# Kernel tuning notes

Hardware: AMD Instinct MI355X
Metric: run time of the kernel (lower is better)

Reference implementation:

```python
import math
import jax, jax.numpy as jnp
from jax import lax
import numpy as np

D_MODEL = 4096
BATCH = 32
SEQ = 256
DEPTH = 4
DEC_BATCH = 2
DEC_SEQ = 4096
PAST_LEN = 512

GRID_W = 64
HEAD_DIM = 128
ATTN_WIDTH = D_MODEL // 2
N_HEADS = ATTN_WIDTH // HEAD_DIM
N_KV_HEADS = N_HEADS // 4
KV_WIDTH = N_KV_HEADS * HEAD_DIM
SSM_WIDTH = D_MODEL // 4
SSM_GROUP = 16
N_SSM_GROUPS = SSM_WIDTH // SSM_GROUP
SSM_STATE = 64
FFT_WIDTH = D_MODEL // 4
N_FFT_GROUPS = 4
FFT_GROUP = FFT_WIDTH // N_FFT_GROUPS
MIX_WIDTH = ATTN_WIDTH + SSM_WIDTH + FFT_WIDTH
IN_SIZES = (ATTN_WIDTH, KV_WIDTH, KV_WIDTH, ATTN_WIDTH, SSM_WIDTH, SSM_WIDTH, FFT_WIDTH, FFT_WIDTH)
IN_WIDTH = 2 * ATTN_WIDTH + 2 * KV_WIDTH + 2 * SSM_WIDTH + 2 * FFT_WIDTH
Q_BLOCK = 128
ROPE_THETA = 10000.0
ROPE_PAIRS = HEAD_DIM // 4
NORM_EPS = 1e-6


def rms_norm(x, g):
    xf = x.astype(jnp.float32)
    y = xf * lax.rsqrt(jnp.mean(xf * xf, axis=-1, keepdims=True) + NORM_EPS)
    return (y * g.astype(jnp.float32)).astype(x.dtype)


def grid_angles(n_tokens):
    rows = n_tokens // GRID_W
    row = jnp.repeat(jnp.arange(rows, dtype=jnp.float32), GRID_W)
    col = jnp.tile(jnp.arange(GRID_W, dtype=jnp.float32), rows)
    inv = ROPE_THETA ** (-jnp.arange(ROPE_PAIRS, dtype=jnp.float32) / ROPE_PAIRS)
    return row[:, None] * inv[None, :], col[:, None] * inv[None, :]


def rope_1d(x, ang):
    r = ang.shape[-1]
    x1, x2 = x[..., :r], x[..., r:]
    cos = jnp.cos(ang)[None, :, None, :]
    sin = jnp.sin(ang)[None, :, None, :]
    return jnp.concatenate([x1 * cos - x2 * sin, x1 * sin + x2 * cos], axis=-1)


def axial_rope(x, row_ang, col_ang):
    half = HEAD_DIM // 2
    xf = x.astype(jnp.float32)
    out = jnp.concatenate([rope_1d(xf[..., :half], row_ang), rope_1d(xf[..., half:], col_ang)], axis=-1)
    return out.astype(x.dtype)


def blocked_attention(q, k, v):
    bsz, lq = q.shape[0], q.shape[1]
    nb = lq // Q_BLOCK
    grp = N_HEADS // N_KV_HEADS
    qb = q.reshape(bsz, nb, Q_BLOCK, N_KV_HEADS, grp, HEAD_DIM).transpose(1, 0, 2, 3, 4, 5)
    scale = HEAD_DIM ** -0.5

    def one_block(qblk):
        s = jnp.einsum('bqkgd,bskd->bkgqs', qblk, k, preferred_element_type=jnp.float32) * scale
        p = jax.nn.softmax(s, axis=-1)
        return jnp.einsum('bkgqs,bskd->bqkgd', p.astype(v.dtype), v)

    o = lax.map(one_block, qb)
    return o.transpose(1, 0, 2, 3, 4, 5).reshape(bsz, lq, N_HEADS * HEAD_DIM)


def zoh(lam_re, lam_im, log_step, b_re, b_im):
    lr = lam_re.astype(jnp.float32)
    li = lam_im.astype(jnp.float32)
    dt = jnp.exp(log_step.astype(jnp.float32))[:, None]
    mag = jnp.exp(lr * dt)
    ang = li * dt
    ab_re, ab_im = mag * jnp.cos(ang), mag * jnp.sin(ang)
    nr, ni = ab_re - 1.0, ab_im
    den = lr * lr + li * li
    f_re = (nr * lr + ni * li) / den
    f_im = (ni * lr - nr * li) / den
    br, bi = b_re.astype(jnp.float32), b_im.astype(jnp.float32)
    bb_re = f_re[..., None] * br - f_im[..., None] * bi
    bb_im = f_re[..., None] * bi + f_im[..., None] * br
    return ab_re, ab_im, bb_re, bb_im


def linrec_combine(e1, e2):
    a1r, a1i, b1r, b1i = e1
    a2r, a2i, b2r, b2i = e2
    return (a2r * a1r - a2i * a1i,
            a2r * a1i + a2i * a1r,
            a2r * b1r - a2i * b1i + b2r,
            a2r * b1i + a2i * b1r + b2i)


def ssm_direction(u, lam_re, lam_im, log_step, b_re, b_im, c_re, c_im, h0_re, h0_im, reverse):
    ab_re, ab_im, bb_re, bb_im = zoh(lam_re, lam_im, log_step, b_re, b_im)
    if reverse:
        u = jnp.flip(u, axis=1)
    bu_re = jnp.einsum('blgc,gpc->blgp', u, bb_re)
    bu_im = jnp.einsum('blgc,gpc->blgp', u, bb_im)
    a_re = jnp.broadcast_to(ab_re, bu_re.shape)
    a_im = jnp.broadcast_to(ab_im, bu_im.shape)
    cum_r, cum_i, s_r, s_i = lax.associative_scan(linrec_combine, (a_re, a_im, bu_re, bu_im), axis=1)
    h0r = h0_re.astype(jnp.float32)[:, None]
    h0i = h0_im.astype(jnp.float32)[:, None]
    h_r = cum_r * h0r - cum_i * h0i + s_r
    h_i = cum_r * h0i + cum_i * h0r + s_i
    y = (jnp.einsum('blgp,gcp->blgc', h_r, c_re.astype(jnp.float32))
         - jnp.einsum('blgp,gcp->blgc', h_i, c_im.astype(jnp.float32)))
    if reverse:
        y = jnp.flip(y, axis=1)
    return y, h_r[:, -1], h_i[:, -1]


def ssm_branch(u, p, h0):
    bsz, length = u.shape[0], u.shape[1]
    uf = u.astype(jnp.float32).reshape(bsz, length, N_SSM_GROUPS, SSM_GROUP)
    y_f, fr, fi = ssm_direction(uf, p['lam_re'][0], p['lam_im'][0], p['log_step'][0], p['b_re'][0], p['b_im'][0],
                                p['c_re'][0], p['c_im'][0], h0[0][0], h0[0][1], False)
    y_b, br, bi = ssm_direction(uf, p['lam_re'][1], p['lam_im'][1], p['log_step'][1], p['b_re'][1], p['b_im'][1],
                                p['c_re'][1], p['c_im'][1], h0[1][0], h0[1][1], True)
    y = ((y_f + y_b).reshape(bsz, length, SSM_WIDTH)
         + p['d_skip'].astype(jnp.float32) * uf.reshape(bsz, length, SSM_WIDTH))
    z = y.astype(u.dtype) @ p['w_glu']
    a, g = jnp.split(z, 2, axis=-1)
    return a * jax.nn.sigmoid(g), ((fr, fi), (br, bi))


def fourier_branch(f, w_fft):
    bsz, length = f.shape[0], f.shape[1]
    fg = f.astype(jnp.float32).reshape(bsz, length, N_FFT_GROUPS, FFT_GROUP)
    mixed = jnp.real(jnp.fft.fft2(fg, axes=(1, 3), norm='ortho'))
    return mixed.reshape(bsz, length, FFT_WIDTH).astype(f.dtype) @ w_fft


def modulated_input(x, cvec, p):
    mod = jax.nn.silu(cvec) @ p['w_mod'] + p['b_mod']
    shift, scale, gate = jnp.split(mod[:, None, :], 3, axis=-1)
    h = rms_norm(x, p['norm_g']) * (1 + scale) + shift
    return h @ p['w_in'], gate


def split_proj(proj):
    idx = np.cumsum(IN_SIZES)[:-1].tolist()
    return jnp.split(proj, idx, axis=-1)


def mixer_layer(x, cvec, p, ctx_k=None, ctx_v=None, h0=None, angles=None):
    bsz, length = x.shape[0], x.shape[1]
    proj, gate = modulated_input(x, cvec, p)
    q, k, v, g_attn, u, g_ssm, f, g_fft = split_proj(proj)
    q = rms_norm(q.reshape(bsz, length, N_HEADS, HEAD_DIM), p['q_norm'])
    k = rms_norm(k.reshape(bsz, length, N_KV_HEADS, HEAD_DIM), p['k_norm'])
    v = v.reshape(bsz, length, N_KV_HEADS, HEAD_DIM)
    if angles is None:
        keys, vals = k, v
        zeros = jnp.zeros((bsz, N_SSM_GROUPS, SSM_STATE), jnp.float32)
        h0 = ((zeros, zeros), (zeros, zeros))
    else:
        q = axial_rope(q, angles[0], angles[1])
        k = axial_rope(k, angles[0], angles[1])
        keys = jnp.concatenate([ctx_k.astype(k.dtype), k], axis=1)
        vals = jnp.concatenate([ctx_v.astype(v.dtype), v], axis=1)
    attn = blocked_attention(q, keys, vals) * jax.nn.silu(g_attn)
    ssm, finals = ssm_branch(u, p, h0)
    ssm = ssm * jax.nn.silu(g_ssm)
    four = fourier_branch(f, p['w_fft']) * jax.nn.silu(g_fft)
    out = jnp.concatenate([attn, ssm.astype(attn.dtype), four.astype(attn.dtype)], axis=-1) @ p['w_out']
    return x + gate * out, k, v, finals


def layer_params(l, norm_g, w_mod, b_mod, w_in, q_norm, k_norm, lam_re, lam_im, log_step,
                 b_re, b_im, c_re, c_im, d_skip, w_glu, w_fft, w_out):
    return dict(norm_g=norm_g[l], w_mod=w_mod[l], b_mod=b_mod[l], w_in=w_in[l],
                q_norm=q_norm[l], k_norm=k_norm[l], lam_re=lam_re[l], lam_im=lam_im[l],
                log_step=log_step[l], b_re=b_re[l], b_im=b_im[l], c_re=c_re[l], c_im=c_im[l],
                d_skip=d_skip[l], w_glu=w_glu[l], w_fft=w_fft[l], w_out=w_out[l])


def setup_inputs(seed: int = 0) -> dict:
    key = jax.random.key(seed)
    ks = jax.random.split(key, 32)
    f32 = jnp.float32

    def nrm(k, shape, s):
        return s * jax.random.normal(k, shape, f32)

    n_idx = jnp.arange(SSM_STATE, dtype=f32)
    ssm_shape = (DEPTH, 2, N_SSM_GROUPS, SSM_STATE)
    state_shape = (DEC_BATCH, DEPTH, N_SSM_GROUPS, SSM_STATE)
    kv_shape = (DEC_BATCH, DEPTH, PAST_LEN, N_KV_HEADS, HEAD_DIM)
    return {
        'x_prompt': nrm(ks[0], (BATCH, SEQ, D_MODEL), 1.0),
        'x_sample': nrm(ks[1], (DEC_BATCH, DEC_SEQ, D_MODEL), 1.0),
        'cache_k': nrm(ks[2], kv_shape, 1.0),
        'cache_v': nrm(ks[3], kv_shape, 1.0),
        'state_fwd_re': nrm(ks[4], state_shape, 0.5),
        'state_fwd_im': nrm(ks[5], state_shape, 0.5),
        'state_bwd_re': nrm(ks[6], state_shape, 0.5),
        'state_bwd_im': nrm(ks[7], state_shape, 0.5),
        'c': nrm(ks[8], (DEC_BATCH, D_MODEL), 1.0),
        'c_ctx': nrm(ks[9], (D_MODEL,), 1.0),
        'norm_g': 1.0 + nrm(ks[10], (DEPTH, D_MODEL), 0.02),
        'w_mod': nrm(ks[11], (DEPTH, D_MODEL, 3 * D_MODEL), 0.5 * D_MODEL ** -0.5),
        'b_mod': nrm(ks[12], (DEPTH, 3 * D_MODEL), 0.01),
        'w_in': nrm(ks[13], (DEPTH, D_MODEL, IN_WIDTH), D_MODEL ** -0.5),
        'q_norm': 1.0 + nrm(ks[14], (DEPTH, HEAD_DIM), 0.02),
        'k_norm': 1.0 + nrm(ks[15], (DEPTH, HEAD_DIM), 0.02),
        'lam_re': -0.5 + nrm(ks[16], ssm_shape, 0.01),
        'lam_im': math.pi * n_idx + nrm(ks[17], ssm_shape, 0.01),
        'log_step': jax.random.uniform(ks[18], (DEPTH, 2, N_SSM_GROUPS), f32,
                                       minval=math.log(1e-3), maxval=math.log(1e-1)),
        'b_re': nrm(ks[19], (DEPTH, 2, N_SSM_GROUPS, SSM_STATE, SSM_GROUP), (2 * SSM_GROUP) ** -0.5),
        'b_im': nrm(ks[20], (DEPTH, 2, N_SSM_GROUPS, SSM_STATE, SSM_GROUP), (2 * SSM_GROUP) ** -0.5),
        'c_re': nrm(ks[21], (DEPTH, 2, N_SSM_GROUPS, SSM_GROUP, SSM_STATE), (2 * SSM_STATE) ** -0.5),
# ... rest of the reference not shown
```

## Files before the change

### kernel.hip

```cpp
#include <hip/hip_runtime.h>
#include <cstdio>
#include <cstdint>

#ifndef MK_ONE_LAUNCH
#define MK_ONE_LAUNCH 1
#endif

#ifndef GEMM1_ALIGN
#define GEMM1_ALIGN true
#endif
#ifndef DUP_MASK
#define DUP_MASK 0
#endif
#define DUP(k) for (int rep_ = 0; rep_ < (((DUP_MASK) >> (k)) & 1) + 1; ++rep_)
#define LAS __attribute__((address_space(3)))
#define GAS __attribute__((address_space(1)))
typedef unsigned short bf16;
typedef unsigned v4u __attribute__((ext_vector_type(4)));
typedef unsigned v2u __attribute__((ext_vector_type(2)));
typedef float f32x4 __attribute__((ext_vector_type(4)));
typedef float f32x2 __attribute__((ext_vector_type(2)));
typedef short bf16x8 __attribute__((ext_vector_type(8)));
typedef short s16x4 __attribute__((ext_vector_type(4)));
typedef float f32x16 __attribute__((ext_vector_type(16)));
// ... 156 lines not shown
        cA = nA; cB = nB; nt = nnt; ++ui;
        if constexpr (ALIGN_EPI) { if (wr == 1) PG8_BAR; }
    }
    PG8_WAIT_V(0);
    if constexpr (!ALIGN_EPI) { if (wr == 0) PG8_BAR; }
    PG8_BAR;
#undef PG8_SA
#undef PG8_SB
#undef PG8_STAGE
#undef PG8_LDA
#undef PG8_LDB
#undef PG8_MMA
#undef PG8_WAIT_V
#undef PG8_WAIT_L
#undef PG8_BAR
#undef PG8_SCHED
}

struct EpiProj {
    static constexpr bool PERM = true;
    bf16* proj; bf16* a2;
    __device__ __forceinline__ void operator()(const f32x4 (&acc)[2][2][4][2], const Unit& u, int wr, int wc, int fr, int fq) const {
        const int pn = u.pn; const bool gate = (pn >= 12 && pn < 20) || (pn >= 24 && pn < 28) || (pn >= 32); const bool isu = (pn >= 20 && pn < 24);
        const int row0 = u.pm * BM + wr * 64 + fr, col0 = pn * BM + wc * 32 + 8 * fq;
#pragma unroll
        for (int ai = 0; ai < 2; ++ai)
#pragma unroll
            for (int m = 0; m < 4; ++m) { const int row = row0 + ai * HALF + m * 16;
#pragma unroll
                for (int bj = 0; bj < 2; ++bj) { f32x4 v0 = acc[ai][bj][m][0], v1 = acc[ai][bj][m][1];
                    if (gate) {
#pragma unroll
                        for (int j = 0; j < 4; ++j) { v0[j] = silu_f(v0[j]); v1[j] = silu_f(v1[j]); } }
                    v4u w; w.x = cvt_pk_bf16(v0[0], v0[1]); w.y = cvt_pk_bf16(v0[2], v0[3]); w.z = cvt_pk_bf16(v1[0], v1[1]); w.w = cvt_pk_bf16(v1[2], v1[3]);
                    const int col = col0 + bj * HALF;
                    bf16* dst;
                    if (isu) { const int g = (col - OFF_U) >> 4, c0 = col & 15; dst = a2 + ((size_t)(g * 1024 + (row >> 4)) * 512 + (row & 15) * 16 + c0); }
                    else dst = proj + (size_t)row * INW + col;
                    *(v4u*)dst = w; } }
    }
};
struct EpiBf16 {
    static constexpr bool PERM = true;
    float scale;
    __device__ __forceinline__ void operator()(const f32x4 (&acc)[2][2][4][2], const Unit& u, int wr, int wc, int fr, int fq) const {
        bf16* base = (bf16*)u.c; const int ldc = u.ldc; const int row0 = wr * 64 + fr, col0 = wc * 32 + 8 * fq;
#pragma unroll
        for (int ai = 0; ai < 2; ++ai)
#pragma unroll
            for (int m = 0; m < 4; ++m) { bf16* rowp = base + (size_t)(row0 + ai * HALF + m * 16) * ldc + col0;
#pragma unroll
                for (int bj = 0; bj < 2; ++bj) { const f32x4 v0 = acc[ai][bj][m][0] * scale, v1 = acc[ai][bj][m][1] * scale;
                    v4u w; w.x = cvt_pk_bf16(v0[0], v0[1]); w.y = cvt_pk_bf16(v0[2], v0[3]); w.z = cvt_pk_bf16(v1[0], v1[1]); w.w = cvt_pk_bf16(v1[2], v1[3]);
                    *(v4u*)(rowp + bj * HALF) = w; } }
    }
};
struct EpiBf16X {
    static constexpr bool PERM = true;
    float scale; int aoff, boff;
    __device__ __forceinline__ void operator()(const f32x4 (&acc)[2][2][4][2], const Unit& u, int wr, int wc, int fr, int fq) const {
        bf16* base = (bf16*)u.c; const int ldc = u.ldc; const int row0 = wr * 64 + fr, col0 = wc * 32 + 8 * fq;
#pragma unroll
        for (int ai = 0; ai < 2; ++ai)
#pragma unroll
            for (int m = 0; m < 4; ++m) { bf16* rowp = base + (ai * aoff + (row0 + m * 16) * ldc + col0);
#pragma unroll
                for (int bj = 0; bj < 2; ++bj) { const f32x4 v0 = acc[ai][bj][m][0] * scale, v1 = acc[ai][bj][m][1] * scale;
                    v4u w; w.x = cvt_pk_bf16(v0[0], v0[1]); w.y = cvt_pk_bf16(v0[2], v0[3]); w.z = cvt_pk_bf16(v1[0], v1[1]); w.w = cvt_pk_bf16(v1[2], v1[3]);
                    *(v4u*)(rowp + bj * boff) = w; } }
    }
};
struct EpiF32 {
    static constexpr bool PERM = false;
    __device__ __forceinline__ void operator()(const f32x4 (&acc)[2][2][4][2], const Unit& u, int wr, int wc, int fr, int fq) const {
        float* base = (float*)u.c; const int ldc = u.ldc; const int row0 = wr * 64 + fr, col0 = wc * 32 + 4 * fq;
#pragma unroll
        for (int ai = 0; ai < 2; ++ai)
#pragma unroll
            for (int m = 0; m < 4; ++m) { float* rowp = base + (size_t)(row0 + ai * HALF + m * 16) * ldc + col0;
#pragma unroll
                for (int bj = 0; bj < 2; ++bj)
#pragma unroll
                    for (int n = 0; n < 2; ++n) *(f32x4*)(rowp + bj * HALF + n * 16) = acc[ai][bj][m][n]; }
    }
};
struct EpiSsmY {
    static constexpr bool PERM = true;
    bf16* yssm;
    __device__ __forceinline__ void operator()(const f32x4 (&acc)[2][2][4][2], const Unit& u, int wr, int wc, int fr, int fq) const {
        const int row0 = u.z + wr * 64 + fr, col0 = wc * 32 + 8 * fq, g = u.pn;
#pragma unroll
        for (int ai = 0; ai < 2; ++ai)
#pragma unroll
            for (int m = 0; m < 4; ++m) { const int chunk = row0 + ai * HALF + m * 16;
#pragma unroll
                for (int bj = 0; bj < 2; ++bj) { const f32x4 v0 = acc[ai][bj][m][0], v1 = acc[ai][bj][m][1];
                    v4u w; w.x = cvt_pk_bf16(v0[0], v0[1]); w.y = cvt_pk_bf16(v0[2], v0[3]); w.z = cvt_pk_bf16(v1[0], v1[1]); w.w = cvt_pk_bf16(v1[2], v1[3]);
                    const int col = col0 + bj * HALF, i = col >> 4, c0 = col & 15;
                    *(v4u*)(yssm + (size_t)(chunk * 16 + i) * 1024 + g * 16 + c0) = w; } }
    }
};
struct EpiGlu {
    static constexpr bool PERM = true;
    const bf16* proj; bf16* mix;
    __device__ __forceinline__ void operator()(const f32x4 (&acc)[2][2][4][2], const Unit& u, int wr, int wc, int fr, int fq) const {
        const int row0 = u.pm * BM + wr * 64 + fr, col0 = u.pn * HALF + wc * 32 + 8 * fq;
#pragma unroll
        for (int ai = 0; ai < 2; ++ai)
#pragma unroll
            for (int m = 0; m < 4; ++m) { const int row = row0 + ai * HALF + m * 16;
                const v4u gs = *(const v4u*)(proj + (size_t)row * INW + OFF_GS + col0);
                const f32x4 a0 = acc[ai][0][m][0], a1 = acc[ai][0][m][1], g0 = acc[ai][1][m][0], g1 = acc[ai][1][m][1];
                float o[8];
#pragma unroll
                for (int j = 0; j < 4; ++j) { o[j] = a0[j] * sigmoid_f(g0[j]); o[4 + j] = a1[j] * sigmoid_f(g1[j]); }
                o[0] *= bf_lo(gs.x); o[1] *= bf_hi(gs.x); o[2] *= bf_lo(gs.y); o[3] *= bf_hi(gs.y); o[4] *= bf_lo(gs.z); o[5] *= bf_hi(gs.z); o[6] *= bf_lo(gs.w); o[7] *= bf_hi(gs.w);
                v4u w; w.x = cvt_pk_bf16(o[0], o[1]); w.y = cvt_pk_bf16(o[2], o[3]); w.z = cvt_pk_bf16(o[4], o[5]); w.w = cvt_pk_bf16(o[6], o[7]);
                *(v4u*)(mix + (size_t)row * DM + 2048 + col0) = w; }
    }
};
struct EpiFftW {
    static constexpr bool PERM = true;
    const bf16* proj; bf16* mix;
    __device__ __forceinline__ void operator()(const f32x4 (&acc)[2][2][4][2], const Unit& u, int wr, int wc, int fr, int fq) const {
        const int row0 = u.pm * BM + wr * 64 + fr, col0 = u.pn * BM + wc * 32 + 8 * fq;
#pragma unroll
        for (int ai = 0; ai < 2; ++ai)
#pragma unroll
            for (int m = 0; m < 4; ++m) { const int row = row0 + ai * HALF + m * 16;
#pragma unroll
                for (int bj = 0; bj < 2; ++bj) { const int col = col0 + bj * HALF;
                    const v4u gs = *(const v4u*)(proj + (size_t)row * INW + OFF_GF + col);
                    const f32x4 v0 = acc[ai][bj][m][0], v1 = acc[ai][bj][m][1];
                    v4u w; w.x = cvt_pk_bf16(v0[0] * bf_lo(gs.x), v0[1] * bf_hi(gs.x)); w.y = cvt_pk_bf16(v0[2] * bf_lo(gs.y), v0[3] * bf_hi(gs.y));
                    w.z = cvt_pk_bf16(v1[0] * bf_lo(gs.z), v1[1] * bf_hi(gs.z)); w.w = cvt_pk_bf16(v1[2] * bf_lo(gs.w), v1[3] * bf_hi(gs.w));
                    *(v4u*)(mix + (size_t)row * DM + 3072 + col) = w; } }
    }
};
struct EpiOut {
    static constexpr bool PERM = true;
    bf16* delta; const float* modl;
    __device__ __forceinline__ void operator()(const f32x4 (&acc)[2][2][4][2], const Unit& u, int wr, int wc, int fr, int fq) const {
        const int rt = u.pm * BM; const int v = rt < NCTX ? 0 : (rt < NCTX + 4096 ? 1 : 2);
        const float* gv = modl + v * 12288 + 8192;
        const int row0 = rt + wr * 64 + fr, col0 = u.pn * BM + wc * 32 + 8 * fq;
        f32x4 gt[2][2];
#pragma unroll
        for (int bj = 0; bj < 2; ++bj)
#pragma unroll
            for (int n = 0; n < 2; ++n) gt[bj][n] = *(const f32x4*)(gv + col0 + bj * HALF + n * 4);
#pragma unroll
        for (int ai = 0; ai < 2; ++ai)
#pragma unroll
            for (int m = 0; m < 4; ++m) { bf16* rowp = delta + (size_t)(row0 + ai * HALF + m * 16) * DM + col0;
#pragma unroll
                for (int bj = 0; bj < 2; ++bj) { const f32x4 v0 = acc[ai][bj][m][0] * gt[bj][0], v1 = acc[ai][bj][m][1] * gt[bj][1];
                    v4u w; w.x = cvt_pk_bf16(v0[0], v0[1]); w.y = cvt_pk_bf16(v0[2], v0[3]); w.z = cvt_pk_bf16(v1[0], v1[1]); w.w = cvt_pk_bf16(v1[2], v1[3]);
                    *(v4u*)(rowp + bj * HALF) = w; } }
    }
};
}

namespace att {
constexpr int D = 128, QBLK = 32, KVBLK = 64;
constexpr float SCALE = 0.088388347648318440f;
constexpr float THR = 8.f;
// ... 429 lines not shown
                for (int j = 0; j < 8; ++j) { const v4u d = *(const v4u*)((dr + (lo2 + (j >> 2) * 4096u)) + (j & 3) * 1024);
                    x[2 * j] += (f32x4){bf_lo(d.x), bf_hi(d.x), bf_lo(d.y), bf_hi(d.y)}; x[2 * j + 1] += (f32x4){bf_lo(d.z), bf_hi(d.z), bf_lo(d.w), bf_hi(d.w)};
                    v4u w; w.x = cvt_pk_bf16(x[2 * j].x, x[2 * j].y); w.y = cvt_pk_bf16(x[2 * j].z, x[2 * j].w); w.z = cvt_pk_bf16(x[2 * j + 1].x, x[2 * j + 1].y); w.w = cvt_pk_bf16(x[2 * j + 1].z, x[2 * j + 1].w);
                    *(v4u*)((xb + (lo2 + (j >> 2) * 4096u)) + (j & 3) * 1024) = w; }
            }
#pragma unroll
            for (int j = 0; j < 16; ++j) ss += (x[j].x * x[j].x + x[j].y * x[j].y) + (x[j].z * x[j].z + x[j].w * x[j].w);
            const float rstd = rsqrtf(wave_sum(ss, lane) * (1.0f / DM) + NORM_EPS);
            char* orow = (char*)(H + (size_t)m * DM);
#pragma unroll
            for (int j = 0; j < 8; ++j) { const f32x4 y0 = x[2 * j] * rstd * avl[(2 * j) * 64 + lane] + svl[(2 * j) * 64 + lane], y1 = x[2 * j + 1] * rstd * avl[(2 * j + 1) * 64 + lane] + svl[(2 * j + 1) * 64 + lane];
                v4u w; w.x = cvt_pk_bf16(y0.x, y0.y); w.y = cvt_pk_bf16(y0.z, y0.w); w.z = cvt_pk_bf16(y1.x, y1.y); w.w = cvt_pk_bf16(y1.z, y1.w);
                *(v4u*)((orow + (lo2 + (j >> 2) * 4096u)) + (j & 3) * 1024) = w;
                if ((j & 1) == 1) asm volatile("" ::: "memory"); }
        }
    }
    __syncthreads();
}
__device__ __forceinline__ void final_norm(KAP A, int gw, int NGW, int lane) {
    const float* fg = A->in[I_FNG];
    const unsigned lo2 = (unsigned)lane * 16u, lo4 = (unsigned)lane * 32u;
    f32x4 gv[16];
#pragma unroll
    for (int j = 0; j < 8; ++j) { gv[2 * j] = ldg16(fg, lo4 + (j >> 1) * 4096u, (j & 1) * 2048); gv[2 * j + 1] = ldg16(fg, lo4 + (j >> 1) * 4096u, (j & 1) * 2048 + 16); }
    for (int ci = gw; ci < NTOK / 8; ci += NGW) {
#pragma unroll 2
        for (int r = 0; r < 8; ++r) { const int m = ci * 8 + r;
            char* xr = (char*)(A->out + (size_t)m * DM);
            const char* xs = (const char*)((const bf16*)(A->ws + (((DEPTH - 1) & 1) ? WS_XBF2 : WS_XBF)) + (size_t)m * DM);
            const char* dr = (const char*)((const bf16*)(A->ws + (((DEPTH - 1) & 1) ? WS_DELTA2 : WS_DELTA)) + (size_t)m * DM);
            f32x4 x[16]; float ss = 0.f;
#pragma unroll
            for (int j = 0; j < 8; ++j) { const v4u xv = *(const v4u*)((xs + (lo2 + (j >> 2) * 4096u)) + (j & 3) * 1024); const v4u d = *(const v4u*)((dr + (lo2 + (j >> 2) * 4096u)) + (j & 3) * 1024);
                x[2 * j] = (f32x4){bf_lo(xv.x) + bf_lo(d.x), bf_hi(xv.x) + bf_hi(d.x), bf_lo(xv.y) + bf_lo(d.y), bf_hi(xv.y) + bf_hi(d.y)};
                x[2 * j + 1] = (f32x4){bf_lo(xv.z) + bf_lo(d.z), bf_hi(xv.z) + bf_hi(d.z), bf_lo(xv.w) + bf_lo(d.w), bf_hi(xv.w) + bf_hi(d.w)}; }
#pragma unroll
            for (int j = 0; j < 16; ++j) ss += (x[j].x * x[j].x + x[j].y * x[j].y) + (x[j].z * x[j].z + x[j].w * x[j].w);
            const float rstd = rsqrtf(wave_sum(ss, lane) * (1.0f / DM) + NORM_EPS);
#pragma unroll
            for (int j = 0; j < 8; ++j) { *(f32x4*)((xr + (lo4 + (j >> 1) * 4096u)) + (j & 1) * 2048) = x[2 * j] * rstd * gv[2 * j]; *(f32x4*)((xr + (lo4 + (j >> 1) * 4096u)) + (j & 1) * 2048 + 16) = x[2 * j + 1] * rstd * gv[2 * j + 1];
                if ((j & 1) == 1) asm volatile("" ::: "memory"); }
        }
    }
}

__device__ __forceinline__ void kv_prep(KAP A, int l, int gw, int NGW, int lane) {
    const bf16* PROJ = (const bf16*)(A->ws + WS_PROJ);
    const f32x2* rope = (const f32x2*)(A->ws + WS_ROPE);
    const int hl = lane & 15;
    const f32x4 kn0 = *(const f32x4*)(A->in[I_KN] + l * 128 + hl * 8), kn1 = *(const f32x4*)(A->in[I_KN] + l * 128 + hl * 8 + 4);
    for (int ci = gw; ci < NTOK / 4; ci += NGW) {
        const int m0 = ci * 4; const bool ctx = m0 < NCTX;
        v4u kr[4], vr[4];
#pragma unroll
        for (int r = 0; r < 4; ++r) { const bf16* pr = PROJ + (size_t)(m0 + r) * INW; kr[r] = *(const v4u*)(pr + OFF_K + 8 * lane); vr[r] = *(const v4u*)(pr + OFF_V + 8 * lane); }
#pragma unroll
        for (int r = 0; r < 4; ++r) { const int m = m0 + r;
            float k[8] = {bf_lo(kr[r].x), bf_hi(kr[r].x), bf_lo(kr[r].y), bf_hi(kr[r].y), bf_lo(kr[r].z), bf_hi(kr[r].z), bf_lo(kr[r].w), bf_hi(kr[r].w)};
            float ss = 0.f;
#pragma unroll
            for (int j = 0; j < 8; ++j) ss += k[j] * k[j];
            ss += shflx(ss, lane, 1); ss += shflx(ss, lane, 2); ss += shflx(ss, lane, 4); ss += shflx(ss, lane, 8);
            const float rstd = rsqrtf(ss * (1.0f / 128.0f) + NORM_EPS);
#pragma unroll
            for (int j = 0; j < 4; ++j) { k[j] *= rstd * kn0[j]; k[4 + j] *= rstd * kn1[j]; }
            if (ctx) {
                const int b = m >> 8, t = m & 255; const size_t oi = (((size_t)(b * 4 + l) * 256 + t) * 512 + 8 * lane);
                float* ok = A->out + OUT_NEWK + oi; *(f32x4*)ok = (f32x4){k[0], k[1], k[2], k[3]}; *(f32x4*)(ok + 4) = (f32x4){k[4], k[5], k[6], k[7]};
                float* ov = A->out + OUT_NEWV + oi; *(f32x4*)ov = (f32x4){bf_lo(vr[r].x), bf_hi(vr[r].x), bf_lo(vr[r].y), bf_hi(vr[r].y)}; *(f32x4*)(ov + 4) = (f32x4){bf_lo(vr[r].z), bf_hi(vr[r].z), bf_lo(vr[r].w), bf_hi(vr[r].w)};
            } else {
                const int t = (m - NCTX) & 4095, pos = hl < 8 ? (t >> 6) : (t & 63); const f32x2* rp = rope + pos * 32 + (lane & 3) * 8; const bool first = (lane & 4) == 0;
#pragma unroll
                for (int j = 0; j < 8; ++j) { const float other = shflx(k[j], lane, 4); const f32x2 cs = rp[j];
                    k[j] = first ? (k[j] * cs.x - other * cs.y) : (other * cs.y + k[j] * cs.x); }
            }
            v4u w; w.x = cvt_pk_bf16(k[0], k[1]); w.y = cvt_pk_bf16(k[2], k[3]); w.z = cvt_pk_bf16(k[4], k[5]); w.w = cvt_pk_bf16(k[6], k[7]);
            *(v4u*)((bf16*)(A->ws + WS_KC) + (size_t)m * 512 + 8 * lane) = w;
            *(v4u*)((bf16*)(A->ws + WS_VC) + (size_t)m * 512 + 8 * lane) = vr[r];
        }
    }
}

__device__ __forceinline__ void ssm_scan(KAP A, int l, int g, int mt, int tid, LAS unsigned char* lds) {
    const float* S = (const float*)(A->ws + WS_SBUF) + (size_t)g * 1024 * 256;
    bf16* A2 = (bf16*)(A->ws + WS_A2) + (size_t)g * 1024 * 512;
    const int blk = tid >> 5, sub = tid & 31, dir = sub >> 4, p0 = (sub & 15) * 4;
    f32x4 ar, ai;
    { const f32x4* a4 = (const f32x4*)((const float*)(A->ws + WS_A16) + (((size_t)(l * 2 + dir) * 64 + g) * 64 + p0) * 2); const f32x4 t0 = a4[0], t1 = a4[1];
      ar = (f32x4){t0.x, t0.z, t1.x, t1.z}; ai = (f32x4){t0.y, t0.w, t1.y, t1.w}; }
    const int ecol = 256 + dir * 128 + p0, scol = dir * 128 + p0;
    LAS f32x4* T = (LAS f32x4*)lds;
    LAS f32x4* EB = T + 16 * 32 * 2;
    const bool lat = mt >= 2;
    const int rb = mt * 256 + blk * 16;
    f32x4 sr[16], si[16];
#pragma unroll
    for (int i = 0; i < 16; ++i) { const int row = rb + (dir ? 15 - i : i); sr[i] = *(const f32x4*)(S + (size_t)row * 256 + scol); si[i] = *(const f32x4*)(S + (size_t)row * 256 + scol + 64); }
    f32x4 er = {0.f, 0.f, 0.f, 0.f}, ei = er;
    if (lat) {
#pragma unroll
        for (int i = 0; i < 16; ++i) { const f32x4 nr = ar * er - ai * ei + sr[i], ni = ar * ei + ai * er + si[i]; er = nr; ei = ni; }
        T[(blk * 32 + sub) * 2] = er; T[(blk * 32 + sub) * 2 + 1] = ei;
        __syncthreads();
        if (tid < 32) { const int b = mt - 2; const size_t si0 = (((size_t)b * 4 + l) * 64 + g) * 64 + p0;
            f32x4 cr = *(const f32x4*)(A->in[dir ? I_SBR : I_SFR] + si0), ci = *(const f32x4*)(A->in[dir ? I_SBI : I_SFI] + si0);
            f32x4 qr = ar, qi = ai;
#pragma unroll
            for (int k = 0; k < 4; ++k) { const f32x4 t = qr * qr - qi * qi; qi = 2.f * qr * qi; qr = t; }
#pragma unroll 1
            for (int jb = 0; jb < 16; ++jb) { const int bb = dir ? 15 - jb : jb; EB[(bb * 32 + sub) * 2] = cr; EB[(bb * 32 + sub) * 2 + 1] = ci;
                const f32x4 tr = T[(bb * 32 + sub) * 2], ti = T[(bb * 32 + sub) * 2 + 1];
                const f32x4 nr = qr * cr - qi * ci + tr, ni = qr * ci + qi * cr + ti; cr = nr; ci = ni; } }
        __syncthreads();
        er = EB[(blk * 32 + sub) * 2]; ei = EB[(blk * 32 + sub) * 2 + 1];
    }
#pragma unroll
    for (int i = 0; i < 16; ++i) { const int row = rb + (dir ? 15 - i : i);
        v2u wr, wi; wr.x = cvt_pk_bf16(er.x, er.y); wr.y = cvt_pk_bf16(er.z, er.w); wi.x = cvt_pk_bf16(ei.x, ei.y); wi.y = cvt_pk_bf16(ei.z, ei.w);
        *(v2u*)(A2 + (size_t)row * 512 + ecol) = wr; *(v2u*)(A2 + (size_t)row * 512 + ecol + 64) = wi;
        const f32x4 nr = ar * er - ai * ei + sr[i], ni = ar * ei + ai * er + si[i]; er = nr; ei = ni; }
    if (!lat) { const int b = mt * 16 + blk; const size_t oi = (((size_t)b * 4 + l) * 64 + g) * 64 + p0;
        *(f32x4*)(A->out + (dir ? OUT_BRE : OUT_FRE) + oi) = er; *(f32x4*)(A->out + (dir ? OUT_BIM : OUT_FIM) + oi) = ei; }
}
__device__ __forceinline__ void ssm_step1(KAP A, int l, int un, LAS unsigned char* lds, int wv) {
    const int g = un >> 2, mt = un & 3, lg = l * 64 + g;
    pg8::OneUnit S1; S1.u0.a = (const char*)(A->ws + WS_A2) + ((size_t)g * 1024 + mt * 256) * 512 * 2; S1.u0.b = (const char*)(A->ws + WS_PMAT) + (size_t)lg * 256 * 256 * 2;
    S1.u0.c = (char*)(A->ws + WS_SBUF) + ((size_t)g * 1024 + mt * 256) * 256 * 4; S1.u0.ldc = 256; S1.u0.pm = mt; S1.u0.pn = g; S1.u0.z = 0; S1.u0.kt = 4;
    pg8::EpiF32 E; pg8::gemm_phase<pg8::EpiF32, pg8::OneUnit>(lds, wv, 512, 256, S1, E);
}
__device__ __forceinline__ void ssm_step2(KAP A, int l, int un, LAS unsigned char* lds, int wv) {
    const int g = un >> 2, mt = un & 3; const int tid = tid_of(wv); ssm_scan(A, l, g, mt, tid, lds);
}
__device__ __forceinline__ void ssm_step3(KAP A, int l, int un, LAS unsigned char* lds, int wv) {
    const int g = un >> 2, mt = un & 3, lg = l * 64 + g;
    pg8::OneUnit S2; S2.u0.a = (const char*)(A->ws + WS_A2) + ((size_t)g * 1024 + mt * 256) * 512 * 2; S2.u0.b = (const char*)(A->ws + WS_KG) + (size_t)lg * 256 * 512 * 2;
    S2.u0.c = nullptr; S2.u0.ldc = 0; S2.u0.pm = mt; S2.u0.pn = g; S2.u0.z = mt * 256; S2.u0.kt = 8;
    pg8::EpiSsmY E{(bf16*)(A->ws + WS_YSSM)}; pg8::gemm_phase<pg8::EpiSsmY, pg8::OneUnit>(lds, wv, 512, 512, S2, E);
}

struct Fft1Order {
    int G, c; const char* D1; const char* proj; char* zl; char* zc;
    __device__ bool next(int i, pg8::Unit& u) const { const int L = i * G + c; if (L >= 256) return false;
        const int g = L & 3, tt = L >> 2;
        int kt4 = 4; asm volatile("" : "+s"(kt4)); u.kt = kt4;
        u.a = D1; u.b = proj + ((size_t)tt * 256 * INW + OFF_F + g * 256) * 2; u.pm = 0; u.pn = tt; u.z = g;
        if (tt < 32) { u.c = zc + ((size_t)((tt * 4 + g) * 128) * 256) * 2; u.ldc = 256; }
        else { const int b = (tt - 32) >> 4, t0 = ((tt - 32) & 15) * 256; u.c = zl + ((size_t)((b * 4 + g) * 128) * 4096 + t0) * 2; u.ldc = 4096; }
        return true; }
};
struct Fft2LOrder {
    int G, c; const char* D2; const char* z; char* P;
    __device__ bool next(int i, pg8::Unit& u) const { const int L = i * G + c; if (L >= 128) return false;
        const int nt = L & 3, part = (L >> 2) & 1, mt = L >> 3;
        u.kt = 64; u.a = D2 + ((size_t)mt * 256 * 8192 + part * 4096) * 2; u.b = z + (part * ZPART + (size_t)nt * 256 * 4096) * 2; u.pm = mt; u.pn = nt; u.z = part;
        u.c = P + (((size_t)NCTX + (nt >> 1) * 4096 + mt * 256) * PK + (nt & 1) * 512 + part * 128) * 2; u.ldc = PK; return true; }
};
struct Fft2COrder {
    int G, c; const char* D2; const char* z; char* P;
    __device__ bool next(int i, pg8::Unit& u) const { const int L = i * G + c; if (L >= 128) return false;
        const int nt = L & 1, part = (L >> 1) & 1, b = L >> 2;
        u.kt = 4; u.a = D2 + (size_t)part * 256 * 2; u.b = z + (part * ZPART + (size_t)((b * 4 + nt * 2) * 128) * 256) * 2; u.pm = 0; u.pn = nt; u.z = b;
        u.c = P + (((size_t)b * 256) * PK + nt * 512 + part * 128) * 2; u.ldc = PK; return true; }
};
template <int NS, int KS>
__device__ __forceinline__ f32x4 nyq_core(const bf16* arow, size_t lda16, const bf16* bcol, LAS unsigned char* lds, int tid) {
    const int wave = tid >> 6, lane = tid & 63, fq = lane >> 4;
    f32x4 acc[NS];
#pragma unroll
    for (int ns = 0; ns < NS; ++ns) acc[ns] = (f32x4){0.f, 0.f, 0.f, 0.f};
    const int tb = wave * KS * 32 + fq * 8;
#pragma unroll 4
    for (int s2 = 0; s2 < KS; ++s2) { const bf16x8 bv = *(const bf16x8*)(bcol + tb + s2 * 32);
#pragma unroll
        for (int ns = 0; ns < NS; ++ns) { const bf16x8 av = *(const bf16x8*)(arow + ns * lda16 + tb + s2 * 32); acc[ns] = __builtin_amdgcn_mfma_f32_16x16x32_bf16(bv, av, acc[ns], 0, 0, 0); } }
    LAS f32x4* red = (LAS f32x4*)lds;
    __syncthreads();
#pragma unroll
    for (int ns = 0; ns < NS; ++ns) red[(wave * NS + ns) * 64 + lane] = acc[ns];
    __syncthreads();
    f32x4 r = (f32x4){0.f, 0.f, 0.f, 0.f};
    if (tid < NS * 64) {
#pragma unroll
        for (int w = 0; w < 8; ++w) r += red[(w * NS + (tid >> 6)) * 64 + (tid & 63)]; }
    __syncthreads();
    return r;
}
__device__ __forceinline__ void nyq_pass(KAP A, int cA, LAS unsigned char* lds, int wv) {
    const int tid = tid_of(wv); const int fr = tid & 15;
    bf16* P = (bf16*)(A->ws + WS_P);
    {
        const bf16* arow = (const bf16*)(A->ws + WS_D2L) + (size_t)(cA * 32 + fr) * 8192;
        const bf16* bcol = (const bf16*)(A->ws + WS_ZL) + ZPART + (size_t)((fr & 7) * 128) * 4096;
        const f32x4 r = nyq_core<2, 16>(arow, (size_t)16 * 8192, bcol, lds, tid) * (1.0f / 1024.0f);
        const int fq = (tid & 63) >> 4;
        if (tid < 128 && fq < 2) { const int k = cA * 32 + (tid >> 6) * 16 + fr; *(v2u*)(P + ((size_t)NCTX + fq * 4096 + k) * PK + 1024) = (v2u){cvt_pk_bf16(r[0], r[1]), cvt_pk_bf16(r[2], r[3])}; } }
    {
        const int cg = cA & 7, rs = cA >> 3;
        const bf16* arow = (const bf16*)(A->ws + WS_D2C) + (size_t)(rs * 16 + fr) * 512;
        const bf16* bcol = (const bf16*)(A->ws + WS_ZC) + ZPART + (size_t)(((cg * 4 + (fr >> 2)) * 4 + (fr & 3)) * 128) * 256;
        const f32x4 r = nyq_core<1, 1>(arow, 0, bcol, lds, tid) * (1.0f / 256.0f);
        const int fq = (tid & 63) >> 4;
        if (tid < 64) { const int k = rs * 16 + fr, b = cg * 4 + fq; *(v2u*)(P + ((size_t)b * 256 + k) * PK + 1024) = (v2u){cvt_pk_bf16(r[0], r[1]), cvt_pk_bf16(r[2], r[3])}; } }
}

__global__ void __launch_bounds__(NWAVES * 64, 2) hymba_fwd(Args args) {
    extern __shared__ __attribute__((aligned(16))) unsigned char lds_raw[];
    LAS unsigned char* lds = (LAS unsigned char*)lds_raw;
    volatile LAS unsigned* MISC = (volatile LAS unsigned*)(lds + MISC_OFF);
    const int G = gridDim.x, bx = blockIdx.x;
    const int wv = __builtin_amdgcn_readfirstlane(threadIdx.x >> 6);
#define TID_HERE() const int tid = tid_of(wv); const int lane = tid & 63, wave = __builtin_amdgcn_readfirstlane(tid >> 6), gw = bq * NWAVES + wave, NGWq = Gq * NWAVES; (void)lane; (void)gw; (void)NGWq
#define PH_IDS() int Gq = G, bq = bx; asm volatile("" : "+s"(Gq), "+s"(bq))
    for (int u = tid_of(wv); u < (LDS_BYTES - MISC_OFF) / 4; u += NWAVES * 64) ((LAS unsigned*)(lds + MISC_OFF))[u] = 0u;
    __syncthreads();
    int lo, hi; XcdBarrier bar;
    { KA_HERE(); PH_IDS(); lo = ka->ph_lo; hi = ka->ph_hi; unsigned* ctl = (unsigned*)(ka->ws + WS_CTL);
      bar.bar = ctl + CW_BAR; bar.x = 0; bar.st = nullptr;
      if (hi - lo > 1) bar = xcd_barrier_post(ctl + CW_BAR, MISC + 8, tid_of(wv)); }
#define IN(k) (lo <= (k) && (k) < hi)
#define SEAM(k) do { if (IN(k) && IN((k) + 1)) { xcd_barrier(bar, wv); if (((DUP_MASK) >> 12) & 1) xcd_barrier(bar, wv); } } while (0)

    if (IN(0)) DUP(0) { KA_HERE(); PH_IDS(); p0_prologue(ka, lds, Gq, bq, wv); }
    SEAM(0);

    for (int l = 0; l < DEPTH; ++l) for (int lrep_ = 0; lrep_ < 1 + (((DUP_MASK) >> 19) & 1); ++lrep_) {
        const int pb = 1 + 6 * l;
        if (IN(pb)) DUP(1) { KA_HERE(); PH_IDS(); TID_HERE(); pa_norm(ka, l, bq, Gq, tid, lds);
        }
        SEAM(pb);
        if (IN(pb + 1)) DUP(2) {
            KA_HERE(); PH_IDS(); unsigned char* ws = ka->ws;
            pg8::GemmOrder S; S.init(NTOK, INW, Gq, bq, ws + WS_H, DM, ws + WS_WIN + (size_t)l * INW * DM * 2, DM, DM);
            pg8::EpiProj E{(bf16*)(ws + WS_PROJ), (bf16*)(ws + WS_A2)};
            pg8::gemm_phase<pg8::EpiProj, pg8::GemmOrder, GEMM1_ALIGN>(lds, wv, DM, DM, S, E);
        }
        SEAM(pb + 1);
        if (IN(pb + 2)) {
            DUP(16) for (int un = bx; un < 256; un += G) { KA_HERE(); ssm_step1(ka, l, un, lds, wv); }
            DUP(14) { KA_HERE(); PH_IDS(); TID_HERE(); kv_prep(ka, l, gw, NGWq, lane); }
            wg_global_sync();
            DUP(17) { for (int un = bx; un < 256; un += G) { KA_HERE(); ssm_step2(ka, l, un, lds, wv); } __syncthreads(); }
            DUP(3) { KA_HERE(); PH_IDS(); unsigned char* ws = ka->ws;
              Fft1Order S{Gq, bq, (const char*)(ws + WS_D1), (const char*)(ws + WS_PROJ), (char*)(ws + WS_ZL), (char*)(ws + WS_ZC)};
              pg8::EpiBf16X E{1.0f, (int)ZPART, 128}; pg8::gemm_phase<pg8::EpiBf16X, Fft1Order>(lds, wv, 256, INW, S, E); }
            wg_global_sync();
            DUP(18) for (int un = bx; un < 256; un += G) { KA_HERE(); ssm_step3(ka, l, un, lds, wv); }
        }
        SEAM(pb + 2);
        if (IN(pb + 3)) {
            if (bx < (G >> 1)) {
                __syncthreads();
                DUP(7) { KA_HERE(); unsigned char* ws = ka->ws; int nAq = G >> 1, cAq = bx; asm volatile("" : "+s"(nAq), "+s"(cAq));
                  Fft2LOrder S{nAq, cAq, (const char*)(ws + WS_D2L), (const char*)(ws + WS_ZL), (char*)(ws + WS_P)};
                  pg8::EpiBf16X E{1.0f / 1024.0f, 128 * PK, 256}; pg8::gemm_phase<pg8::EpiBf16X, Fft2LOrder>(lds, wv, 8192, 4096, S, E); }
                DUP(8) { KA_HERE(); unsigned char* ws = ka->ws; int nAq = G >> 1, cAq = bx; asm volatile("" : "+s"(nAq), "+s"(cAq));
                  Fft2COrder S{nAq, cAq, (const char*)(ws + WS_D2C), (const char*)(ws + WS_ZC), (char*)(ws + WS_P)};
                  pg8::EpiBf16X E{1.0f / 256.0f, 128 * PK, 256}; pg8::gemm_phase<pg8::EpiBf16X, Fft2COrder>(lds, wv, 512, 256, S, E); }
                DUP(8) { KA_HERE(); for (int it = bx; it < 128; it += (G >> 1)) nyq_pass(ka, it, lds, wv); }
                __syncthreads();
            }
            DUP(5) for (int U = bx; U < 512; U += G) {
                KA_HERE(); PH_IDS(); unsigned char* ws = ka->ws; bf16* const PROJ = (bf16*)(ws + WS_PROJ); bf16* const MIX = (bf16*)(ws + WS_MIX);
                const float* qn = ka->in[I_QN] + l * 128; const f32x2* rope = (const f32x2*)(ws + WS_ROPE);
                const int pr = U & 7, idx = U >> 3, b = pr >> 2, kvh = pr & 3, hq = kvh * 4 + (idx >> 4), qb = idx & 15;
                const size_t row0 = (size_t)NCTX + b * 4096 + qb * 256;
                const bf16* ck = (const bf16*)(ws + WS_CK) + ((size_t)(b * 4 + l) * 512) * 512 + kvh * 128;
                const bf16* cv = (const bf16*)(ws + WS_CV) + ((size_t)(b * 4 + l) * 512) * 512 + kvh * 128;
                const bf16* k1 = (const bf16*)(ws + WS_KC) + ((size_t)NCTX + b * 4096) * 512 + kvh * 128; const bf16* v1 = (const bf16*)(ws + WS_VC) + ((size_t)NCTX + b * 4096) * 512 + kvh * 128;
                att::attn_unit(PROJ + row0 * INW + hq * 128, PROJ + row0 * INW + OFF_GA + hq * 128, MIX + row0 * DM + hq * 128,
                               ck, cv, 512, 8, k1, v1, 512, 64, qn, rope, qb * 256, (char*)lds_raw, wv);
            }
            {
                const int nH = G >> 1, hb = bx >= nH ? 1 : 0, cH = bx - hb * nH, Uend = hb ? 512 : 256;
                DUP(6) for (int U = hb * 256 + cH; U < Uend; U += (hb ? G - nH : nH)) {
                    KA_HERE(); unsigned char* ws = ka->ws; bf16* const PROJ = (bf16*)(ws + WS_PROJ); bf16* const MIX = (bf16*)(ws + WS_MIX);
                    const float* qn = ka->in[I_QN] + l * 128;
                    const int xx = U & 7, idx = U >> 3, b = xx * 4 + (idx >> 4), hq = idx & 15, kvh = hq >> 2;
                    const size_t row0 = (size_t)b * 256;
                    const bf16* k1 = (const bf16*)(ws + WS_KC) + row0 * 512 + kvh * 128; const bf16* v1 = (const bf16*)(ws + WS_VC) + row0 * 512 + kvh * 128;
                    att::attn_unit(PROJ + row0 * INW + hq * 128, PROJ + row0 * INW + OFF_GA + hq * 128, MIX + row0 * DM + hq * 128,
                                   k1, v1, 512, 0, k1, v1, 512, 4, qn, nullptr, 0, (char*)lds_raw, wv);
                }
            }
            if (bx >= (G >> 1)) {
                const int nB = G - (G >> 1), cB = bx - (G >> 1);
                __syncthreads();
                DUP(9) { KA_HERE(); unsigned char* ws = ka->ws; int nBq = nB, cBq = cB; asm volatile("" : "+s"(nBq), "+s"(cBq));
                  pg8::GemmOrder S; S.init(NTOK, 2048, nBq, cBq, ws + WS_YSSM, 1024, ws + WS_WGLU + (size_t)l * 2048 * 1024 * 2, 1024, 1024);
                  pg8::EpiGlu E{(const bf16*)(ws + WS_PROJ), (bf16*)(ws + WS_MIX)}; pg8::gemm_phase<pg8::EpiGlu, pg8::GemmOrder>(lds, wv, 1024, 1024, S, E); }
            }
        }
        SEAM(pb + 3);
        if (IN(pb + 4)) {
            DUP(10) { KA_HERE(); PH_IDS(); unsigned char* ws = ka->ws;
              pg8::GemmOrder S; S.init(NTOK, 1024, Gq, bq, ws + WS_P, PK, ws + WS_WFP + (size_t)l * 1024 * PK * 2, PK, PK);
              pg8::EpiFftW E{(const bf16*)(ws + WS_PROJ), (bf16*)(ws + WS_MIX)}; pg8::gemm_phase<pg8::EpiFftW, pg8::GemmOrder>(lds, wv, PK, PK, S, E); }
        }
        SEAM(pb + 4);
        if (IN(pb + 5)) DUP(11) {
            KA_HERE(); PH_IDS(); unsigned char* ws = ka->ws;
            pg8::GemmOrder S; S.init(NTOK, DM, Gq, bq, ws + WS_MIX, DM, ws + WS_WOUT + (size_t)l * DM * DM * 2, DM, DM);
            pg8::EpiOut E{(bf16*)(ws + ((l & 1) ? WS_DELTA2 : WS_DELTA)), (const float*)(ws + WS_MOD) + (size_t)l * 3 * 12288};
            if (((DUP_MASK) >> 13) & 1) {
                { pg8::SliceOrder<pg8::GemmOrder> S2{S, 0, 2}; pg8::gemm_phase<pg8::EpiOut, pg8::SliceOrder<pg8::GemmOrder>, GEMM1_ALIGN>(lds, wv, DM, DM, S2, E); }
                xcd_barrier(bar, wv);
                { pg8::SliceOrder<pg8::GemmOrder> S2{S, 2, 1000}; pg8::gemm_phase<pg8::EpiOut, pg8::SliceOrder<pg8::GemmOrder>, GEMM1_ALIGN>(lds, wv, DM, DM, S2, E); }
            } else
            pg8::gemm_phase<pg8::EpiOut, pg8::GemmOrder, GEMM1_ALIGN>(lds, wv, DM, DM, S, E);
        }
        SEAM(pb + 5);
    }
    if (IN(25)) DUP(15) { KA_HERE(); PH_IDS(); TID_HERE(); final_norm(ka, gw, NGWq, lane); }
#undef IN
#undef SEAM
}

extern "C" void kernel_launch(void* const* d_in, const int* in_sizes, int n_in, void* d_out, int out_size, void* d_ws, size_t ws_size, hipStream_t stream) {
    static int grid = 0;
    if (grid == 0) {
        if (n_in != 28 || ws_size < WS_END || out_size != 102760448) { fprintf(stderr, "kernel_launch: unexpected shapes (n_in %d, out %d, ws %zu)\n", n_in, out_size, ws_size); grid = -1; return; }
        int dev = 0, cus = 0, per_cu = 0;
        if (hipGetDevice(&dev) != hipSuccess || hipDeviceGetAttribute(&cus, hipDeviceAttributeMultiprocessorCount, dev) != hipSuccess) { grid = -1; return; }
        if (hipFuncSetAttribute((const void*)hymba_fwd, hipFuncAttributeMaxDynamicSharedMemorySize, LDS_BYTES) != hipSuccess) { fprintf(stderr, "kernel_launch: hipFuncSetAttribute failed\n"); grid = -1; return; }
        if (hipOccupancyMaxActiveBlocksPerMultiprocessor(&per_cu, (const void*)hymba_fwd, NWAVES * 64, LDS_BYTES) != hipSuccess || per_cu < 1)
// ... 24 lines not shown
```

Measured before the change: 9.252 ms.

## Fuse SSM step1 GEMM and scan through LDS, dropping a grid-wide sync

The SSM step1 GEMM now writes its output tile as bf16 into a swizzled LDS buffer instead of a global fp32 buffer. The scan (step2) runs in the same workgroup right after it and reads the tile from LDS, which removes one grid-wide barrier and a global round trip. The trade-off is that intermediate S values are rounded to bf16 instead of kept in fp32. Extra block barriers are also added around the LDS reuse.

```diff
diff --git a/kernel.hip b/kernel.hip
--- a/kernel.hip
+++ b/kernel.hip
@@ -262,6 +262,22 @@
                 for (int bj = 0; bj < 2; ++bj)
 #pragma unroll
                     for (int n = 0; n < 2; ++n) *(f32x4*)(rowp + bj * HALF + n * 16) = acc[ai][bj][m][n]; }
+    }
+};
+struct EpiLdsS {
+    static constexpr bool PERM = true;
+    LAS unsigned char* lds;
+    __device__ __forceinline__ void operator()(const f32x4 (&acc)[2][2][4][2], const Unit& u, int wr, int wc, int fr, int fq) const {
+        asm volatile("s_waitcnt vmcnt(0)" ::: "memory"); __builtin_amdgcn_s_barrier();
+        const int row0 = wr * 64 + fr, ch0 = wc * 4 + fq; (void)u;
+#pragma unroll
+        for (int ai = 0; ai < 2; ++ai)
+#pragma unroll
+            for (int m = 0; m < 4; ++m) { const int r = row0 + ai * HALF + m * 16;
+#pragma unroll
+                for (int bj = 0; bj < 2; ++bj) { const f32x4 v0 = acc[ai][bj][m][0], v1 = acc[ai][bj][m][1];
+                    v4u w; w.x = cvt_pk_bf16(v0[0], v0[1]); w.y = cvt_pk_bf16(v0[2], v0[3]); w.z = cvt_pk_bf16(v1[0], v1[1]); w.w = cvt_pk_bf16(v1[2], v1[3]);
+                    *(LAS v4u*)(lds + r * 512 + (((ch0 + bj * 16) ^ fr) << 4)) = w; } }
     }
 };
 struct EpiSsmY {
@@ -857,7 +873,6 @@
 }
 
 __device__ __forceinline__ void ssm_scan(KAP A, int l, int g, int mt, int tid, LAS unsigned char* lds) {
-    const float* S = (const float*)(A->ws + WS_SBUF) + (size_t)g * 1024 * 256;
     bf16* A2 = (bf16*)(A->ws + WS_A2) + (size_t)g * 1024 * 512;
     const int blk = tid >> 5, sub = tid & 31, dir = sub >> 4, p0 = (sub & 15) * 4;
     f32x4 ar, ai;
@@ -870,7 +885,10 @@
     const int rb = mt * 256 + blk * 16;
     f32x4 sr[16], si[16];
 #pragma unroll
-    for (int i = 0; i < 16; ++i) { const int row = rb + (dir ? 15 - i : i); sr[i] = *(const f32x4*)(S + (size_t)row * 256 + scol); si[i] = *(const f32x4*)(S + (size_t)row * 256 + scol + 64); }
+    for (int i = 0; i < 16; ++i) { const int x = dir ? 15 - i : i, rl = blk * 16 + x;
+        const v2u a = *(const LAS v2u*)(lds + rl * 512 + ((((scol >> 3) ^ x) << 4) + (scol & 7) * 2)), b = *(const LAS v2u*)(lds + rl * 512 + (((((scol + 64) >> 3) ^ x) << 4) + (scol & 7) * 2));
+        sr[i] = (f32x4){bf_lo(a.x), bf_hi(a.x), bf_lo(a.y), bf_hi(a.y)}; si[i] = (f32x4){bf_lo(b.x), bf_hi(b.x), bf_lo(b.y), bf_hi(b.y)}; }
+    __syncthreads();
     f32x4 er = {0.f, 0.f, 0.f, 0.f}, ei = er;
     if (lat) {
 #pragma unroll
@@ -900,8 +918,8 @@
 __device__ __forceinline__ void ssm_step1(KAP A, int l, int un, LAS unsigned char* lds, int wv) {
     const int g = un >> 2, mt = un & 3, lg = l * 64 + g;
     pg8::OneUnit S1; S1.u0.a = (const char*)(A->ws + WS_A2) + ((size_t)g * 1024 + mt * 256) * 512 * 2; S1.u0.b = (const char*)(A->ws + WS_PMAT) + (size_t)lg * 256 * 256 * 2;
-    S1.u0.c = (char*)(A->ws + WS_SBUF) + ((size_t)g * 1024 + mt * 256) * 256 * 4; S1.u0.ldc = 256; S1.u0.pm = mt; S1.u0.pn = g; S1.u0.z = 0; S1.u0.kt = 4;
-    pg8::EpiF32 E; pg8::gemm_phase<pg8::EpiF32, pg8::OneUnit>(lds, wv, 512, 256, S1, E);
+    S1.u0.c = nullptr; S1.u0.ldc = 0; S1.u0.pm = mt; S1.u0.pn = g; S1.u0.z = 0; S1.u0.kt = 4;
+    pg8::EpiLdsS E{lds}; pg8::gemm_phase<pg8::EpiLdsS, pg8::OneUnit>(lds, wv, 512, 256, S1, E);
 }
 __device__ __forceinline__ void ssm_step2(KAP A, int l, int un, LAS unsigned char* lds, int wv) {
     const int g = un >> 2, mt = un & 3; const int tid = tid_of(wv); ssm_scan(A, l, g, mt, tid, lds);
@@ -1011,10 +1029,8 @@
         }
         SEAM(pb + 1);
         if (IN(pb + 2)) {
-            DUP(16) for (int un = bx; un < 256; un += G) { KA_HERE(); ssm_step1(ka, l, un, lds, wv); }
+            DUP(16) for (int un = bx; un < 256; un += G) { { KA_HERE(); ssm_step1(ka, l, un, lds, wv); } __syncthreads(); { KA_HERE(); ssm_step2(ka, l, un, lds, wv); } __syncthreads(); }
             DUP(14) { KA_HERE(); PH_IDS(); TID_HERE(); kv_prep(ka, l, gw, NGWq, lane); }
-            wg_global_sync();
-            DUP(17) { for (int un = bx; un < 256; un += G) { KA_HERE(); ssm_step2(ka, l, un, lds, wv); } __syncthreads(); }
             DUP(3) { KA_HERE(); PH_IDS(); unsigned char* ws = ka->ws;
               Fft1Order S{Gq, bq, (const char*)(ws + WS_D1), (const char*)(ws + WS_PROJ), (char*)(ws + WS_ZL), (char*)(ws + WS_ZC)};
               pg8::EpiBf16X E{1.0f, (int)ZPART, 128}; pg8::gemm_phase<pg8::EpiBf16X, Fft1Order>(lds, wv, 256, INW, S, E); }
```

Result: no change. 9.140 ms (-1.2%).
